# Performance work log

Hardware: AMD Instinct MI355X
Metric: run time of the kernel (lower is better)

Reference implementation:

```python
"""Hybrid decoder layer (Hymba-style parallel head groups) over all positions at once.

Each layer:
  u = RMSNorm(h)
  one combined input projection of u -> columns partitioned into
    mLSTM group (4 heads): q, k (short causal conv + SiLU), v, output gate o, input gate i, forget gate f
    dilated sliding-window attention group (8 heads): q, k, v (QK-norm + rotary)
  mLSTM: chunkwise-parallel matrix memory with exponential input gate, sigmoid forget gate, max stabiliser
  attention: every head evaluates the three causal dilated patterns (128,1),(512,4),(2048,16);
             the three outputs are combined per position weighted by their softmax denominators
  concat(mLSTM heads, attention heads) -> one output projection -> residual
  u2 = RMSNorm(h); SwiGLU FFN -> residual

Inputs: x (BATCH, SEQ, D_MODEL) float32 plus per-layer parameters stacked over DEPTH.
Output: (BATCH, SEQ, D_MODEL).
"""
import jax
import jax.numpy as jnp
from jax import lax
import numpy as np

D_MODEL = 2048
BATCH = 2
SEQ = 4096
DEPTH = 1

M_HEADS = 4
A_HEADS = 8
M_V_DIM = D_MODEL // 2 // M_HEADS
M_QK_DIM = M_V_DIM // 2
A_HEAD_DIM = D_MODEL // 2 // A_HEADS
M_CHUNK = 64
CONV_WIDTH = 4
GATE_CAP = 15.0
ATTN_PATTERNS = ((128, 1), (512, 4), (2048, 16))
ROPE_THETA = 10000.0
NORM_EPS = 1e-6
D_FF = ((8 * D_MODEL + 3 * 256 - 1) // (3 * 256)) * 256
M_QK_WIDTH = M_HEADS * M_QK_DIM
M_V_WIDTH = M_HEADS * M_V_DIM
A_WIDTH = A_HEADS * A_HEAD_DIM
MIX_WIDTH = M_V_WIDTH + A_WIDTH
SPLIT_SIZES = (M_QK_WIDTH, M_QK_WIDTH, M_V_WIDTH, M_V_WIDTH, M_HEADS, M_HEADS, A_WIDTH, A_WIDTH, A_WIDTH)
IN_WIDTH = 2 * M_QK_WIDTH + 2 * M_V_WIDTH + 2 * M_HEADS + 3 * A_WIDTH


def rms_norm(x, w):
    xf = x.astype(jnp.float32)
    y = xf * lax.rsqrt(jnp.mean(xf * xf, axis=-1, keepdims=True) + NORM_EPS)
    return y * w.astype(jnp.float32)


def to_heads(t, n_heads):
    b, s, _ = t.shape
    return t.reshape(b, s, n_heads, -1).transpose(0, 2, 1, 3)


def from_heads(t):
    b, h, s, d = t.shape
    return t.transpose(0, 2, 1, 3).reshape(b, s, h * d)


def soft_cap(z):
    return GATE_CAP * jnp.tanh(z / GATE_CAP)


def causal_short_conv(x, w, b):
    k_width = w.shape[0]
    s = x.shape[1]
    xp = jnp.pad(x, ((0, 0), (k_width - 1, 0), (0, 0)))
    y = b
    for j in range(k_width):
        y = y + w[j] * xp[:, j:j + s]
    return y


def rope_tables(s, dim):
    inv_freq = ROPE_THETA ** (-jnp.arange(0, dim, 2, dtype=jnp.float32) / dim)
    ang = jnp.arange(s, dtype=jnp.float32)[:, None] * inv_freq[None, :]
    return jnp.cos(ang), jnp.sin(ang)


def apply_rope(x, cos, sin):
    half = x.shape[-1] // 2
    x1, x2 = x[..., :half], x[..., half:]
    return jnp.concatenate([x1 * cos - x2 * sin, x2 * cos + x1 * sin], axis=-1)


def mlstm_chunkwise(q, k, v, i_pre, f_pre):
    """q,k (B,H,S,Dk), v (B,H,S,Dv), i_pre/f_pre (B,H,S) -> h (B,H,S,Dv), all float32."""
    b, h, s, dk = q.shape
    dv = v.shape[-1]
    L = M_CHUNK
    nc = s // L
    q = q.reshape(b, h, nc, L, dk) * (dk ** -0.5)
    k = k.reshape(b, h, nc, L, dk)
    v = v.reshape(b, h, nc, L, dv)
    log_i = i_pre.reshape(b, h, nc, L)
    log_f = jax.nn.log_sigmoid(f_pre).reshape(b, h, nc, L)
    cum_f = jnp.cumsum(log_f, axis=-1)
    g = cum_f[..., -1]
    a = g[..., None] - cum_f + log_i
    m_loc = jnp.max(a, axis=-1)
    w_state = jnp.exp(a - m_loc[..., None])
    kv_c = jnp.einsum('bhcl,bhcld,bhcle->bhcde', w_state, k, v)
    n_c = jnp.einsum('bhcl,bhcld->bhcd', w_state, k)

    def step(carry, inp):
        c_st, n_st, m_st = carry
        kv, nn, ml, gg = inp
        m_new = jnp.maximum(gg + m_st, ml)
        s_old = jnp.exp(gg + m_st - m_new)
        s_new = jnp.exp(ml - m_new)
        c_new = s_old[..., None, None] * c_st + s_new[..., None, None] * kv
        n_new = s_old[..., None] * n_st + s_new[..., None] * nn
        return (c_new, n_new, m_new), (c_st, n_st, m_st)

    init = (jnp.zeros((b, h, dk, dv), jnp.float32), jnp.zeros((b, h, dk), jnp.float32),
            jnp.zeros((b, h), jnp.float32))
    xs = (jnp.moveaxis(kv_c, 2, 0), jnp.moveaxis(n_c, 2, 0), jnp.moveaxis(m_loc, 2, 0), jnp.moveaxis(g, 2, 0))
    _, (c_prev, n_prev, m_prev) = lax.scan(step, init, xs)
    c_prev = jnp.moveaxis(c_prev, 0, 2)
    n_prev = jnp.moveaxis(n_prev, 0, 2)
    m_prev = jnp.moveaxis(m_prev, 0, 2)

    causal = jnp.tril(jnp.ones((L, L), dtype=bool))
    d_log = cum_f[..., :, None] - cum_f[..., None, :] + log_i[..., None, :]
    d_log = jnp.where(causal, d_log, -jnp.inf)
    inter_log = cum_f + m_prev[..., None]
    m_t = jnp.maximum(inter_log, jnp.max(d_log, axis=-1))
    p_intra = jnp.exp(d_log - m_t[..., None])
    w_inter = jnp.exp(inter_log - m_t)
    s_qk = jnp.einsum('bhctd,bhcsd->bhcts', q, k) * p_intra
    num = (w_inter[..., None] * jnp.einsum('bhctd,bhcde->bhcte', q, c_prev)
           + jnp.einsum('bhcts,bhcse->bhcte', s_qk, v))
    den = w_inter * jnp.einsum('bhctd,bhcd->bhct', q, n_prev) + jnp.sum(s_qk, axis=-1)
    out = num / jnp.maximum(jnp.abs(den), jnp.exp(-m_t))[..., None]
    return out.reshape(b, h, s, dv)


def dilated_window_attention(q, k, v, window, dilation):
    """Causal: query t attends to t, t-d, ..., t-window. q,k,v (B,H,S,Dh) float32.
    Returns output (B,H,S,Dh) and log softmax denominator (B,H,S)."""
    b, h, s, dh = q.shape
    w_sub = window // dilation
    L = s // dilation
    nb = -(-L // w_sub)
    lp = nb * w_sub

    def to_sub(t):
        t = t.reshape(b, h, L, dilation, dh).transpose(0, 1, 3, 2, 4)
        return jnp.pad(t, ((0, 0), (0, 0), (0, 0), (0, lp - L), (0, 0)))

    def band(t):
        t = jnp.pad(t, ((0, 0), (0, 0), (0, 0), (w_sub, 0), (0, 0))).reshape(b, h, dilation, nb + 1, w_sub, dh)
        return jnp.concatenate([t[:, :, :, :-1], t[:, :, :, 1:]], axis=4)

    qb = to_sub(q).reshape(b, h, dilation, nb, w_sub, dh)
    kb = band(to_sub(k))
    vb = band(to_sub(v))
    scores = jnp.einsum('bhrnqd,bhrnkd->bhrnqk', qb, kb) * (dh ** -0.5)
    qi = jnp.arange(w_sub)[:, None]
    kj = jnp.arange(2 * w_sub)[None, :]
    blk = jnp.arange(nb)[:, None, None]
    dist = qi + w_sub - kj
    valid = (dist >= 0) & (dist <= w_sub) & (blk * w_sub + kj - w_sub >= 0)
    scores = jnp.where(valid, scores, -jnp.inf)
    m = jnp.max(scores, axis=-1, keepdims=True)
    p = jnp.exp(scores - m)
    den = jnp.sum(p, axis=-1)
    o = jnp.einsum('bhrnqk,bhrnkd->bhrnqd', p, vb) / den[..., None]
    lse = m[..., 0] + jnp.log(den)
    o = o.reshape(b, h, dilation, lp, dh)[:, :, :, :L].transpose(0, 1, 3, 2, 4).reshape(b, h, s, dh)
    lse = lse.reshape(b, h, dilation, lp)[:, :, :, :L].transpose(0, 1, 3, 2).reshape(b, h, s)
    return o, lse


def setup_inputs(seed: int = 0) -> dict:
    key = jax.random.key(seed)
    ks = jax.random.split(key, 20)
    f32 = jnp.float32

    def nrm(k, shape, scale):
        return jax.random.normal(k, shape, f32) * scale

    return {
        "x": nrm(ks[0], (BATCH, SEQ, D_MODEL), 1.0),
        "norm1_w": 1.0 + nrm(ks[1], (DEPTH, D_MODEL), 0.02),
        "w_in": nrm(ks[2], (DEPTH, D_MODEL, IN_WIDTH), D_MODEL ** -0.5),
        "conv_w": nrm(ks[3], (DEPTH, CONV_WIDTH, 2 * M_QK_WIDTH), CONV_WIDTH ** -0.5),
        "conv_b": nrm(ks[4], (DEPTH, 2 * M_QK_WIDTH), 0.01),
        "igate_b": nrm(ks[5], (DEPTH, M_HEADS), 0.1),
        "fgate_b": jnp.linspace(3.0, 6.0, M_HEADS, dtype=f32) + nrm(ks[6], (DEPTH, M_HEADS), 0.1),
        "q_norm_w": 1.0 + nrm(ks[7], (DEPTH, A_HEAD_DIM), 0.02),
        "k_norm_w": 1.0 + nrm(ks[8], (DEPTH, A_HEAD_DIM), 0.02),
        "mlstm_norm_w": 1.0 + nrm(ks[9], (DEPTH, M_HEADS, M_V_DIM), 0.02),
        "attn_norm_w": 1.0 + nrm(ks[10], (DEPTH, A_HEADS, A_HEAD_DIM), 0.02),
        "w_out": nrm(ks[11], (DEPTH, MIX_WIDTH, D_MODEL), MIX_WIDTH ** -0.5),
        "norm2_w": 1.0 + nrm(ks[12], (DEPTH, D_MODEL), 0.02),
        "w_gate": nrm(ks[13], (DEPTH, D_MODEL, D_FF), D_MODEL ** -0.5),
        "w_up": nrm(ks[14], (DEPTH, D_MODEL, D_FF), D_MODEL ** -0.5),
        "w_down": nrm(ks[15], (DEPTH, D_FF, D_MODEL), D_FF ** -0.5),
    }


def reference(x, norm1_w, w_in, conv_w, conv_b, igate_b, fgate_b, q_norm_w, k_norm_w,
              mlstm_norm_w, attn_norm_w, w_out, norm2_w, w_gate, w_up, w_down):
    dtype = x.dtype
    s = x.shape[1]
    cos, sin = rope_tables(s, A_HEAD_DIM)
    split_points = np.cumsum(SPLIT_SIZES)[:-1].tolist()
    h = x
    for l in range(DEPTH):
        u = rms_norm(h, norm1_w[l]).astype(dtype)
        proj = jnp.matmul(u, w_in[l]).astype(jnp.float32)
        mq, mk, mv, mo, mi, mf, aq, ak, av = jnp.split(proj, split_points, axis=-1)

        qk = jax.nn.silu(causal_short_conv(jnp.concatenate([mq, mk], axis=-1),
                                           conv_w[l].astype(jnp.float32), conv_b[l].astype(jnp.float32)))
        mq, mk = qk[..., :M_QK_WIDTH], qk[..., M_QK_WIDTH:]
        i_pre = soft_cap(mi + igate_b[l].astype(jnp.float32)).transpose(0, 2, 1)
        f_pre = soft_cap(mf + fgate_b[l].astype(jnp.float32)).transpose(0, 2, 1)
        hm = mlstm_chunkwise(to_heads(mq, M_HEADS), to_heads(mk, M_HEADS), to_heads(mv, M_HEADS), i_pre, f_pre)
        hm = rms_norm(hm, mlstm_norm_w[l][:, None, :])
        hm = from_heads(hm) * jax.nn.sigmoid(mo)

        qa = apply_rope(rms_norm(to_heads(aq, A_HEADS), q_norm_w[l]), cos, sin)
        ka = apply_rope(rms_norm(to_heads(ak, A_HEADS), k_norm_w[l]), cos, sin)
        va = to_heads(av, A_HEADS)
        outs = []
        lses = []
        for window, dilation in ATTN_PATTERNS:
            o_p, lse_p = dilated_window_attention(qa, ka, va, window, dilation)
            outs.append(o_p)
            lses.append(lse_p)
        alpha = jax.nn.softmax(jnp.stack(lses, axis=0), axis=0)
        ha = jnp.einsum('pbhs,pbhsd->bhsd', alpha, jnp.stack(outs, axis=0))
        ha = from_heads(rms_norm(ha, attn_norm_w[l][:, None, :]))

        mix = jnp.concatenate([hm, ha], axis=-1).astype(dtype)
        h = h + jnp.matmul(mix, w_out[l])

        u2 = rms_norm(h, norm2_w[l]).astype(dtype)
        ff = jax.nn.silu(jnp.matmul(u2, w_gate[l])) * jnp.matmul(u2, w_up[l])
        h = h + jnp.matmul(ff, w_down[l])
    return h.astype(dtype)
```

## Files before the change

### kernel.hip

```cpp
#include <hip/hip_runtime.h>
#include <cstdio>
#include <cstdint>

#define LAS __attribute__((address_space(3)))
#define GAS __attribute__((address_space(1)))
typedef unsigned short bf16;
typedef short bf16x8 __attribute__((ext_vector_type(8)));
typedef short s16x4 __attribute__((ext_vector_type(4)));
typedef float f32x4 __attribute__((ext_vector_type(4)));
typedef float f32x2 __attribute__((ext_vector_type(2)));
typedef unsigned u32x4 __attribute__((ext_vector_type(4)));
typedef unsigned u32x2 __attribute__((ext_vector_type(2)));
typedef __bf16 bf16x2_t __attribute__((ext_vector_type(2)));

constexpr int BATCH = 2, SEQ = 4096, DM = 2048, MTOK = BATCH * SEQ;
constexpr int INW = 6152, NPROJ = 6144, DFF = 5632, NGU = 2 * DFF;
constexpr int PC_MQ = 0, PC_MK = 512, PC_MO = 1024, PC_MV = 2048, PC_AQ = 3072, PC_AK = 4096, PC_AV = 5120;
constexpr float NORM_EPS = 1e-6f;
constexpr int NWAVES = 8;

constexpr size_t MiB = 1u << 20;
constexpr size_t WS_CTL = 0, CTL_ZERO_BYTES = 1 * MiB;
constexpr size_t WS_GLI = 1 * MiB;
constexpr size_t WS_GLF = WS_GLI + 128 * 1024;
// ... 362 lines not shown
        const int l = rr + 32 * half, t = c * 64 + l;
        float y[8];
#pragma unroll
        for (int e = 0; e < 8; ++e) y[e] = bb[e];
#pragma unroll
        for (int j = 0; j < 4; ++j) { const int tt = t - 3 + j;
            if (tt >= 0) { const u32x4 raw = *(const u32x4*)(proj + (size_t)(b * SEQ + tt) * NPROJ + col0 + cc); float x[8]; unpack8(raw, x);
#pragma unroll
                for (int e = 0; e < 8; ++e) y[e] += w[j][e] * x[e]; } }
        float sc = rscale;
        if (ROWW) sc *= __shfl(wlane, l);
#pragma unroll
        for (int e = 0; e < 8; ++e) y[e] = y[e] / (1.0f + __expf(-y[e])) * sc;
        *(LAS u32x4*)(tile + l * 288 + cc * 2) = pack8(y);
    }
}
__device__ __forceinline__ void v_tile(const bf16* proj, int b, int c, int h, LAS unsigned char* tile, int tid) {
#pragma unroll
    for (int p = 0; p < 4; ++p) { const int row = p * 16 + (tid >> 5), ch = tid & 31;
        const u32x4 v = *(const u32x4*)(proj + (size_t)(b * SEQ + c * 64 + row) * NPROJ + PC_MV + h * 256 + ch * 8);
        *(LAS u32x4*)(tile + row * 544 + ch * 16) = v; }
}

template <bool FINAL>
__device__ __forceinline__ void attn_unit(bf16* proj, const float* rcos, const float* rsin, const float* qnw, const float* anw, int b, int h, int d, int r, int n,
                                          LAS unsigned char* lds, bf16* po0, float* pl0, bf16* po1, float* pl1, int tid, int lane, int wave, bool dry) {
    const int j = lane & 15, g = lane >> 4, qp = j >> 2, p = lane & 3;
    const int qi = 16 * wave + j;
    const int tq = (128 * n + qi) * d + r;
    bf16* qrow = proj + (size_t)(b * SEQ + tq) * NPROJ + PC_AQ + h * 128;
    const int srow = tid >> 4, sch = tid & 15;
    const bf16* kcol = proj + (size_t)b * SEQ * NPROJ + PC_AK + h * 128 + sch * 8;
    const bf16* vcol = kcol + (PC_AV - PC_AK);
    const int kt0 = (n == 0) ? 4 : 0;
    const int sub0 = 128 * (n - 1) + srow;
    u32x4 rk[3], rv[3];
#define AT_ISSUE(t) do { if ((t) < 8) { const size_t tok_ = (size_t)((sub0 + 32 * (t)) * d + r); rk[(t) % 3] = *(const u32x4*)(kcol + tok_ * NPROJ); rv[(t) % 3] = *(const u32x4*)(vcol + tok_ * NPROJ); } } while (0)
#define AT_WRITE(t) do { LAS unsigned char* Kn_ = lds + ((t) & 1) * 18432; *(LAS u32x4*)(Kn_ + srow * 288 + sch * 16) = rk[(t) % 3]; *(LAS u32x4*)(Kn_ + 9216 + srow * 288 + sch * 16) = rv[(t) % 3]; } while (0)
#define WG_BAR() do { asm volatile("s_waitcnt lgkmcnt(0)" ::: "memory"); __builtin_amdgcn_s_barrier(); asm volatile("" ::: "memory"); } while (0)
    if (kt0 == 0) { AT_ISSUE(0); AT_ISSUE(1); AT_ISSUE(2); } else { AT_ISSUE(4); AT_ISSUE(5); AT_ISSUE(6); }
    bf16x8 qf[4];
    {
        float q[4][8]; float ss = 0.f;
#pragma unroll
        for (int ks = 0; ks < 4; ++ks) { const u32x4 raw = *(const u32x4*)(qrow + 32 * ks + 8 * g); unpack8(raw, q[ks]);
#pragma unroll
            for (int e = 0; e < 8; ++e) ss += q[ks][e] * q[ks][e]; }
        ss += __shfl_xor(ss, 16); ss += __shfl_xor(ss, 32);
        const float rq = 1.0f / sqrtf(ss * (1.0f / 128.0f) + NORM_EPS);
#pragma unroll
        for (int ks = 0; ks < 2; ++ks) {
            const int c0 = 32 * ks + 8 * g;
#pragma unroll
            for (int e4 = 0; e4 < 2; ++e4) {
                const f32x4 cs = *(const f32x4*)(rcos + tq * 64 + c0 + 4 * e4), sn = *(const f32x4*)(rsin + tq * 64 + c0 + 4 * e4);
                const f32x4 w1 = *(const f32x4*)(qnw + c0 + 4 * e4), w2 = *(const f32x4*)(qnw + 64 + c0 + 4 * e4);
#pragma unroll
                for (int e = 0; e < 4; ++e) { const float y1 = q[ks][4 * e4 + e] * rq * w1[e], y2 = q[ks + 2][4 * e4 + e] * rq * w2[e];
                    q[ks][4 * e4 + e] = y1 * cs[e] - y2 * sn[e]; q[ks + 2][4 * e4 + e] = y2 * cs[e] + y1 * sn[e]; }
            }
        }
#pragma unroll
        for (int ks = 0; ks < 4; ++ks) { const u32x4 w = pack8(q[ks]); qf[ks] = __builtin_bit_cast(bf16x8, w); }
    }
    if (kt0 == 0) AT_WRITE(0); else AT_WRITE(4);
    WG_BAR();
    float m_run = -1e30f, l_run = 0.f;
    f32x4 o[8];
#pragma unroll
    for (int nf = 0; nf < 8; ++nf) o[nf] = (f32x4){0.f, 0.f, 0.f, 0.f};
    const float SC = 0.08838834764831845f * 1.4426950408889634f;
    const float NEG = -__builtin_inff();
    const int wlo = wave >> 1;
#define AT_STEP(kt) do { if ((kt) >= kt0) { \
        LAS unsigned char* Kt = lds + ((kt) & 1) * 18432; LAS unsigned char* Vt = Kt + 9216; \
        AT_ISSUE((kt) + 3); \
        if ((kt) >= wlo && (kt) <= wlo + 4) { \
            f32x4 s0 = {0.f, 0.f, 0.f, 0.f}, s1 = {0.f, 0.f, 0.f, 0.f}; \
            _Pragma("unroll") for (int ks = 0; ks < 4; ++ks) { \
                const bf16x8 k0 = *(const LAS bf16x8*)(Kt + j * 288 + (32 * ks + 8 * g) * 2), k1 = *(const LAS bf16x8*)(Kt + (16 + j) * 288 + (32 * ks + 8 * g) * 2); \
                s0 = MFMA16(k0, qf[ks], s0); s1 = MFMA16(k1, qf[ks], s1); } \
            float x[8]; float tmax = NEG; \
            _Pragma("unroll") for (int e = 0; e < 8; ++e) { const int kj = 32 * (kt) + 16 * (e >> 2) + 4 * g + (e & 3); const float sv = (e < 4) ? s0[e & 3] : s1[e & 3]; \
                const bool valid = (kj >= qi) && (kj <= qi + 128); \
                x[e] = valid ? sv * SC : NEG; tmax = fmaxf(tmax, x[e]); } \
            tmax = fmaxf(tmax, __shfl_xor(tmax, 16)); tmax = fmaxf(tmax, __shfl_xor(tmax, 32)); \
            const float m_new = fmaxf(m_run, tmax); \
            const float alpha = __builtin_amdgcn_exp2f(m_run - m_new); \
            float ps = 0.f; \
            _Pragma("unroll") for (int e = 0; e < 8; ++e) { x[e] = __builtin_amdgcn_exp2f(x[e] - m_new); ps += x[e]; } \
            l_run = l_run * alpha + ps; m_run = m_new; \
            _Pragma("unroll") for (int nf = 0; nf < 8; ++nf) o[nf] = o[nf] * alpha; \
            const u32x4 pw = pack8(x); const bf16x8 pb = __builtin_bit_cast(bf16x8, pw); \
            _Pragma("unroll") for (int nf = 0; nf < 8; ++nf) { \
                const s16x4 a0 = vtr(Vt + (4 * g + qp) * 288 + (16 * nf + 4 * p) * 2), a1 = vtr(Vt + (16 + 4 * g + qp) * 288 + (16 * nf + 4 * p) * 2); \
                o[nf] = MFMA16(cat4(a0, a1), pb, o[nf]); } \
        } \
        if ((kt) + 1 < 8) AT_WRITE((kt) + 1); \
        WG_BAR(); } } while (0)
    AT_STEP(0); AT_STEP(1); AT_STEP(2); AT_STEP(3); AT_STEP(4); AT_STEP(5); AT_STEP(6); AT_STEP(7);
#undef AT_STEP
#undef AT_ISSUE
#undef AT_WRITE
    l_run += __shfl_xor(l_run, 16); l_run += __shfl_xor(l_run, 32);
    const float inv = 1.0f / l_run;
    const float lse2 = m_run + __log2f(l_run);
    const size_t trow = (size_t)(b * SEQ + tq);
    if (!FINAL) {
#pragma unroll
        for (int nf = 0; nf < 8; ++nf) { const f32x4 v = o[nf] * inv; u32x2 ww; ww.x = cvtpk(v[0], v[1]); ww.y = cvtpk(v[2], v[3]);
            if (!dry) *(u32x2*)(po0 + trow * 1024 + h * 128 + 16 * nf + 4 * g) = ww; }
        if (g == 0 && !dry) pl0[trow * 8 + h] = lse2;
    } else {
        const float l0 = pl0[trow * 8 + h], l1 = pl1[trow * 8 + h];
        const float M = fmaxf(lse2, fmaxf(l0, l1));
        const float w0 = __builtin_amdgcn_exp2f(l0 - M), w1 = __builtin_amdgcn_exp2f(l1 - M), wc = __builtin_amdgcn_exp2f(lse2 - M);
        const float wi_ = 1.0f / (w0 + w1 + wc); const float c0 = w0 * wi_, c1 = w1 * wi_, cc = wc * wi_ * inv;
        float ss = 0.f;
#pragma unroll
        for (int nf = 0; nf < 8; ++nf) { const int e = h * 128 + 16 * nf + 4 * g;
            const u32x2 a0 = *(const u32x2*)(po0 + trow * 1024 + e), a1 = *(const u32x2*)(po1 + trow * 1024 + e);
            f32x4 v = o[nf] * cc;
            v[0] += c0 * bf_lo(a0.x) + c1 * bf_lo(a1.x); v[1] += c0 * bf_hi(a0.x) + c1 * bf_hi(a1.x); v[2] += c0 * bf_lo(a0.y) + c1 * bf_lo(a1.y); v[3] += c0 * bf_hi(a0.y) + c1 * bf_hi(a1.y);
            o[nf] = v; ss += (v[0] * v[0] + v[1] * v[1]) + (v[2] * v[2] + v[3] * v[3]); }
        ss += __shfl_xor(ss, 16); ss += __shfl_xor(ss, 32);
        const float rn = 1.0f / sqrtf(ss * (1.0f / 128.0f) + NORM_EPS);
#pragma unroll
        for (int nf = 0; nf < 8; ++nf) { const int e = 16 * nf + 4 * g; const f32x4 w = *(const f32x4*)(anw + h * 128 + e); const f32x4 v = o[nf] * rn * w;
            u32x2 ww; ww.x = cvtpk(v[0], v[1]); ww.y = cvtpk(v[2], v[3]); if (!dry) *(u32x2*)(qrow + e) = ww; }
    }
}

#ifndef PROBE_PHASE
#define PROBE_PHASE -1
#endif
#define REP_BEGIN(k) for (int rep_ = (PROBE_PHASE == (k)) ? 0 : 1; rep_ < 2; ++rep_) { const bool dry = (rep_ == 0) && (a.dry != 0); (void)dry; \
    int tid = threadIdx.x; asm volatile("" : "+v"(tid)); const int lane = tid & 63, wave = __builtin_amdgcn_readfirstlane(tid >> 6); \
    const int gw = vcu * NWAVES + wave, gt = vcu * (NWAVES * 64) + tid; (void)lane; (void)wave; (void)gw; (void)gt;
#define REP_END }

__global__ void __launch_bounds__(NWAVES * 64, 2) hymba_fwd(Args a) {
    extern __shared__ __attribute__((aligned(16))) unsigned char lds_raw[];
    LAS unsigned char* lds = (LAS unsigned char*)lds_raw;
    volatile LAS unsigned* MISC = (volatile LAS unsigned*)(lds + MISC_OFF);
    const int tid = threadIdx.x, lane = tid & 63, wave = __builtin_amdgcn_readfirstlane(tid >> 6);
    const int G = gridDim.x; const int bx = blockIdx.x; const int vcu = (G % 8 == 0) ? (bx % 8) * (G / 8) + bx / 8 : bx;
    unsigned char* ws = a.ws;
    unsigned* ctl = (unsigned*)(ws + WS_CTL);
    float* gli = (float*)(ws + WS_GLI); float* glf = (float*)(ws + WS_GLF); float* sumsq = (float*)(ws + WS_SUMSQ);
    float* msc_g = (float*)(ws + WS_MSC); float* msc_ml = msc_g + 512; float* msc_mp = msc_g + 1024;
    float* ncb = (float*)(ws + WS_NC);
    float* rcos = (float*)(ws + WS_COS); float* rsin = (float*)(ws + WS_SIN);
// ... 63 lines not shown
            for (int gi = 0; gi < 8; ++gi) { float t = 0.f;
#pragma unroll
                for (int j = 0; j < 8; ++j) { const f32x4 w4 = *(const LAS f32x4*)(wg + gi * DM + 256 * j + 4 * lane); t += (v[j][0] * w4[0] + v[j][1] * w4[1]) + (v[j][2] * w4[2] + v[j][3] * w4[3]); }
                t = wave_sum(t); z = (lane == gi) ? t : z; }
            if (lane < 8) {
                const int hh = lane & 3;
                if (lane < 4) { gli[m * 4 + hh] = 15.0f * tanhf((z + a.igate_b[hh]) * (1.0f / 15.0f)); }
                else { const float fp = 15.0f * tanhf((z + a.fgate_b[hh]) * (1.0f / 15.0f)); glf[m * 4 + hh] = -log1pf(expf(-fp)); }
            }
        }
    REP_END
    xcd_barrier(bar);

    REP_BEGIN(1)
        pg8::Gemm g{Ub, WinT, MTOK, NPROJ, DM, DM}; pg8::StaticOrder S; S.init(MTOK, NPROJ, G, bx);
        pg8::EpiBf16 E{proj, NPROJ};
        pg8::gemm_phase<pg8::EpiBf16, true>(lds, g, S, E);
    REP_END
    xcd_barrier(bar);

    REP_BEGIN(2)
        {
            const int c0 = 4 * (tid & 15), rstride = NGT >> 4;
            const f32x4 w1 = *(const f32x4*)(a.k_norm_w + c0), w2 = *(const f32x4*)(a.k_norm_w + 64 + c0);
            for (int idx0 = gt >> 4; idx0 < MTOK * 8; idx0 += 4 * rstride) {
                u32x2 r1[4], r2[4]; f32x4 cs[4], sn[4];
#pragma unroll
                for (int q = 0; q < 4; ++q) { const int idx = idx0 + q * rstride;
                    if (idx < MTOK * 8) { const int m = idx >> 3, hh = idx & 7, pos = m & (SEQ - 1); const bf16* kp = proj + (size_t)m * NPROJ + PC_AK + hh * 128;
                        r1[q] = *(const u32x2*)(kp + c0); r2[q] = *(const u32x2*)(kp + 64 + c0); cs[q] = *(const f32x4*)(rcos + pos * 64 + c0); sn[q] = *(const f32x4*)(rsin + pos * 64 + c0); } }
#pragma unroll
                for (int q = 0; q < 4; ++q) { const int idx = idx0 + q * rstride;
                    if (idx < MTOK * 8) { const int m = idx >> 3, hh = idx & 7; bf16* kp = proj + (size_t)m * NPROJ + PC_AK + hh * 128;
                        float x1[4] = {bf_lo(r1[q].x), bf_hi(r1[q].x), bf_lo(r1[q].y), bf_hi(r1[q].y)}, x2[4] = {bf_lo(r2[q].x), bf_hi(r2[q].x), bf_lo(r2[q].y), bf_hi(r2[q].y)};
                        float ss = 0.f;
#pragma unroll
                        for (int e = 0; e < 4; ++e) ss += x1[e] * x1[e] + x2[e] * x2[e];
                        ss += __shfl_xor(ss, 1); ss += __shfl_xor(ss, 2); ss += __shfl_xor(ss, 4); ss += __shfl_xor(ss, 8);
                        const float rk = 1.0f / sqrtf(ss * (1.0f / 128.0f) + NORM_EPS);
                        float o1[4], o2[4];
#pragma unroll
                        for (int e = 0; e < 4; ++e) { const float y1 = x1[e] * rk * w1[e], y2 = x2[e] * rk * w2[e]; o1[e] = y1 * cs[q][e] - y2 * sn[q][e]; o2[e] = y2 * cs[q][e] + y1 * sn[q][e]; }
                        u32x2 wv; wv.x = cvtpk(o1[0], o1[1]); wv.y = cvtpk(o1[2], o1[3]); if (!dry) *(u32x2*)(kp + c0) = wv;
                        wv.x = cvtpk(o2[0], o2[1]); wv.y = cvtpk(o2[2], o2[3]); if (!dry) *(u32x2*)(kp + 64 + c0) = wv; } }
            }
        }
        LAS unsigned char* KW = lds; LAS unsigned char* VT = lds + 18432;
        const int g = lane >> 4, qp = (lane & 15) >> 2, p = lane & 3;
        for (int u = vcu; u < 512; u += G) {
            const int b = u >> 8, h = (u >> 6) & 3, c = u & 63;
            const int tok = b * SEQ + c * 64 + lane;
            const float li = gli[tok * 4 + h], lf = glf[tok * 4 + h];
            const float cf = scan_add64(lf, lane);
            const float gsum = __shfl(cf, 63);
            const float av = gsum - cf + li;
            const float ml = wave_max(av);
            const float wst = __expf(av - ml);
            if (tid == 0) { msc_g[u] = gsum; msc_ml[u] = ml; }
            conv_tile<true>(proj, a.conv_w, a.conv_b, b, c, PC_MK + h * 128, 512 + h * 128, 1.0f, wst, KW, tid);
            v_tile(proj, b, c, h, VT, tid);
            __syncthreads();
            f32x4 acc[8][2];
#pragma unroll
            for (int df = 0; df < 8; ++df) { acc[df][0] = (f32x4){0.f, 0.f, 0.f, 0.f}; acc[df][1] = (f32x4){0.f, 0.f, 0.f, 0.f}; }
#pragma unroll
            for (int kk = 0; kk < 2; ++kk) {
                bf16x8 bfr[2];
// ... 42 lines not shown
            }
        }
        for (int id = gt; id < 8 * 128; id += NGT) {
            const int bh = id >> 7, dd = id & 127; float n = 0.f, m = 0.f;
            float* nb_ = ncb + (size_t)bh * 64 * 128 + dd;
#pragma unroll 1
            for (int cb = 0; cb < 64; cb += 32) {
                float xv[32];
#pragma unroll
                for (int i = 0; i < 32; ++i) xv[i] = nb_[(cb + i) * 128];
#pragma unroll
                for (int i = 0; i < 32; ++i) {
                    const float gg = sg[bh * 64 + cb + i], ml = sml[bh * 64 + cb + i];
                    const float mn = fmaxf(gg + m, ml), so = __expf(gg + m - mn), sn = __expf(ml - mn);
                    if (!dry) nb_[(cb + i) * 128] = n;
                    if (dd == 0) msc_mp[bh * 64 + cb + i] = m;
                    n = so * n + sn * xv[i]; m = mn;
                }
            }
        }
        __syncthreads();
    REP_END
    REP_BEGIN(4)
        for (int u = vcu; u < 1024; u += G) {
            int d, b, h, r, n;
            if (u < 512) { d = 4; b = u >> 8; h = (u >> 5) & 7; r = (u >> 3) & 3; n = u & 7; }
            else { const int v = u - 512; d = 16; b = v >> 8; h = (v >> 5) & 7; r = (v >> 1) & 15; n = (v ^ b) & 1; }
            attn_unit<false>(proj, rcos, rsin, a.q_norm_w, a.attn_norm_w, b, h, d, r, n, lds, (d == 4) ? op0 : op1, (d == 4) ? pl0 : pl1, nullptr, nullptr, tid, lane, wave, dry);
        }
    REP_END
    xcd_barrier(bar);

    REP_BEGIN(5)
        LAS unsigned char* QT = lds; LAS unsigned char* KT = lds + 18432; LAS unsigned char* VT = lds + 36864;
        LAS float* NP = (LAS float*)(lds + 71680); LAS float* XCH = (LAS float*)(lds + 72192);
        const int j = lane & 15, g = lane >> 4, qp = j >> 2, p = lane & 3;
        const int tf = wave & 3, eh = wave >> 2;
        for (int u = vcu; u < 512; u += G) {
            const int b = u >> 8, h = (u >> 6) & 3, c = u & 63;
            const int tok = b * SEQ + c * 64 + lane;
            const float li = gli[tok * 4 + h], lf = glf[tok * 4 + h];
            const float cf = scan_add64(lf, lane);
            const float bvec = li - cf;
            const float pm = scan_max64(bvec, lane);
            const float mprev = msc_mp[u];
            const float Mv = fmaxf(mprev, pm);
            const float wiv = __expf(mprev - Mv), emtv = __expf(-cf - Mv);
            const bf16* cp = kvT + ((size_t)u * 256 + 128 * eh + j) * 128 + 8 * g;
            bf16x8 cpre[4][4];
#pragma unroll
            for (int ef = 0; ef < 4; ++ef)
// ... 50 lines not shown
            qn += __shfl_xor(qn, 16); qn += __shfl_xor(qn, 32);
            rowsum += __shfl_xor(rowsum, 16); rowsum += __shfl_xor(rowsum, 32);
            const float den = wi_t * qn + rowsum;
            const float dinv = 1.0f / fmaxf(fabsf(den), emt_t);
            float ssq = 0.f;
#pragma unroll
            for (int ef = 0; ef < 8; ++ef) { ai[ef] = (ae[ef] * wi_t + ai[ef]) * dinv; ssq += (ai[ef][0] * ai[ef][0] + ai[ef][1] * ai[ef][1]) + (ai[ef][2] * ai[ef][2] + ai[ef][3] * ai[ef][3]); }
            ssq += __shfl_xor(ssq, 16); ssq += __shfl_xor(ssq, 32);
            if (g == 0) XCH[eh * 64 + t] = ssq;
            __syncthreads();
            const float rn = 1.0f / sqrtf((XCH[t] + XCH[64 + t]) * (1.0f / 256.0f) + NORM_EPS);
            bf16* orow = proj + (size_t)(b * SEQ + c * 64 + t) * NPROJ;
#pragma unroll
            for (int ef = 0; ef < 8; ++ef) { const int e = 128 * eh + 16 * ef + 4 * g;
                const f32x4 nw = *(const f32x4*)(a.mlstm_norm_w + h * 256 + e);
                const u32x2 mo = *(const u32x2*)(orow + PC_MO + h * 256 + e);
                const float mof[4] = {bf_lo(mo.x), bf_hi(mo.x), bf_lo(mo.y), bf_hi(mo.y)};
                float r4[4];
#pragma unroll
                for (int e2 = 0; e2 < 4; ++e2) r4[e2] = ai[ef][e2] * rn * nw[e2] / (1.0f + __expf(-mof[e2]));
                u32x2 w; w.x = cvtpk(r4[0], r4[1]); w.y = cvtpk(r4[2], r4[3]); if (!dry) *(u32x2*)(orow + PC_MV + h * 256 + e) = w; }
            __syncthreads();
        }
        for (int u = vcu; u < 512; u += G) {
            const int b = u >> 8, h = (u >> 5) & 7, n = u & 31;
            attn_unit<true>(proj, rcos, rsin, a.q_norm_w, a.attn_norm_w, b, h, 1, 0, n, lds, op0, pl0, op1, pl1, tid, lane, wave, dry);
        }
    REP_END
    xcd_barrier(bar);

    REP_BEGIN(6)
        pg8::Gemm g{proj + PC_MV, WoutT, MTOK, DM, DM, NPROJ}; pg8::StaticOrder S; S.init(MTOK, DM, G, bx);
        pg8::EpiRes1 E{a.x, a.out, H1b, sumsq, DM, dry};
        pg8::gemm_phase<pg8::EpiRes1, false>(lds, g, S, E);
    REP_END
    xcd_barrier(bar);

    REP_BEGIN(7)
        pg8::Gemm g{H1b, WguT, MTOK, NGU, DM, DM}; pg8::StaticOrder S; S.init(MTOK, NGU, G, bx);
        pg8::EpiSwiGLU E{FF, DFF, sumsq};
        pg8::gemm_phase<pg8::EpiSwiGLU, true>(lds, g, S, E);
        if (rep_ == 1) {
            const int nfull = (MTOK / 256) * (NGU / 256) - 5 * G;
            const int nidle = G - nfull;
            if (G == 256 ? (bx >= nfull) : true) {
                LAS float* scr = (LAS float*)(lds + wave * 16384);
                constexpr int I_DN = (DFF / 64) * (DM / 32);
                const int w0 = (G == 256) ? (bx - nfull) * NWAVES + wave : gw, nw = (G == 256) ? nidle * NWAVES : NGW;
                for (int it = w0; it < I_DN; it += nw) { const int nblk = DM / 32, kb = it / nblk, nb = it % nblk;
// ... 34 lines not shown
```

Baseline: 983.3 us.

## Pair attention units per workgroup, two query tiles per wave, hoist Q norm+rope

```diff
diff --git a/kernel.hip b/kernel.hip
--- a/kernel.hip
+++ b/kernel.hip
@@ -408,112 +408,134 @@
         *(LAS u32x4*)(tile + row * 544 + ch * 16) = v; }
 }
 
+__device__ __forceinline__ void q_prep(const bf16* qrow, const float* rcos, const float* rsin, const float* qnw, int tq, int g, bf16x8 (&qf)[4]) {
+    float q[4][8]; float ss = 0.f;
+#pragma unroll
+    for (int ks = 0; ks < 4; ++ks) { const u32x4 raw = *(const u32x4*)(qrow + 32 * ks + 8 * g); unpack8(raw, q[ks]);
+#pragma unroll
+        for (int e = 0; e < 8; ++e) ss += q[ks][e] * q[ks][e]; }
+    ss += __shfl_xor(ss, 16); ss += __shfl_xor(ss, 32);
+    const float rq = 1.0f / sqrtf(ss * (1.0f / 128.0f) + NORM_EPS);
+#pragma unroll
+    for (int ks = 0; ks < 2; ++ks) {
+        const int c0 = 32 * ks + 8 * g;
+#pragma unroll
+        for (int e4 = 0; e4 < 2; ++e4) {
+            const f32x4 cs = *(const f32x4*)(rcos + tq * 64 + c0 + 4 * e4), sn = *(const f32x4*)(rsin + tq * 64 + c0 + 4 * e4);
+            const f32x4 w1 = *(const f32x4*)(qnw + c0 + 4 * e4), w2 = *(const f32x4*)(qnw + 64 + c0 + 4 * e4);
+#pragma unroll
+            for (int e = 0; e < 4; ++e) { const float y1 = q[ks][4 * e4 + e] * rq * w1[e], y2 = q[ks + 2][4 * e4 + e] * rq * w2[e];
+                q[ks][4 * e4 + e] = y1 * cs[e] - y2 * sn[e]; q[ks + 2][4 * e4 + e] = y2 * cs[e] + y1 * sn[e]; }
+        }
+    }
+#pragma unroll
+    for (int ks = 0; ks < 4; ++ks) { const u32x4 w = pack8(q[ks]); qf[ks] = __builtin_bit_cast(bf16x8, w); }
+}
+struct AUnit { int b, h, d, r, n; bf16* po0; float* pl0; };
 template <bool FINAL>
-__device__ __forceinline__ void attn_unit(bf16* proj, const float* rcos, const float* rsin, const float* qnw, const float* anw, int b, int h, int d, int r, int n,
-                                          LAS unsigned char* lds, bf16* po0, float* pl0, bf16* po1, float* pl1, int tid, int lane, int wave, bool dry) {
+__device__ __forceinline__ void attn_pair(bf16* proj, const float* rcos, const float* rsin, const float* qnw, const float* anw, const AUnit& ua, const AUnit& ub,
+                                          LAS unsigned char* lds_all, bf16* po1, float* pl1, int tid_in, bool dry) {
+    int tid = tid_in; asm volatile("" : "+v"(tid));
+    const int lane = tid & 63, wave = __builtin_amdgcn_readfirstlane(tid >> 6);
+    const int team = wave >> 2, w4 = wave & 3;
+    const int b = team ? ub.b : ua.b, h = team ? ub.h : ua.h, d = team ? ub.d : ua.d, r = team ? ub.r : ua.r, n = team ? ub.n : ua.n;
+    bf16* po0 = team ? ub.po0 : ua.po0; float* pl0 = team ? ub.pl0 : ua.pl0;
+    LAS unsigned char* lds = lds_all + team * 36864;
     const int j = lane & 15, g = lane >> 4, qp = j >> 2, p = lane & 3;
-    const int qi = 16 * wave + j;
-    const int tq = (128 * n + qi) * d + r;
-    bf16* qrow = proj + (size_t)(b * SEQ + tq) * NPROJ + PC_AQ + h * 128;
-    const int srow = tid >> 4, sch = tid & 15;
+    const int tt = tid & 255, srow = tt >> 4, sch = tt & 15;
     const bf16* kcol = proj + (size_t)b * SEQ * NPROJ + PC_AK + h * 128 + sch * 8;
     const bf16* vcol = kcol + (PC_AV - PC_AK);
     const int kt0 = (n == 0) ? 4 : 0;
     const int sub0 = 128 * (n - 1) + srow;
-    u32x4 rk[3], rv[3];
-#define AT_ISSUE(t) do { if ((t) < 8) { const size_t tok_ = (size_t)((sub0 + 32 * (t)) * d + r); rk[(t) % 3] = *(const u32x4*)(kcol + tok_ * NPROJ); rv[(t) % 3] = *(const u32x4*)(vcol + tok_ * NPROJ); } } while (0)
-#define AT_WRITE(t) do { LAS unsigned char* Kn_ = lds + ((t) & 1) * 18432; *(LAS u32x4*)(Kn_ + srow * 288 + sch * 16) = rk[(t) % 3]; *(LAS u32x4*)(Kn_ + 9216 + srow * 288 + sch * 16) = rv[(t) % 3]; } while (0)
+    u32x4 rk[2][2], rv[2][2];
+#define AT_ISSUE(set, t) do { if ((t) < 8) { _Pragma("unroll") for (int hh_ = 0; hh_ < 2; ++hh_) { const size_t tok_ = (size_t)((sub0 + 32 * (t) + 16 * hh_) * d + r); \
+        rk[set][hh_] = *(const u32x4*)(kcol + tok_ * NPROJ); rv[set][hh_] = *(const u32x4*)(vcol + tok_ * NPROJ); } } } while (0)
+#define AT_WRITE(set, t) do { LAS unsigned char* Kn_ = lds + ((t) & 1) * 18432; _Pragma("unroll") for (int hh_ = 0; hh_ < 2; ++hh_) { \
+        *(LAS u32x4*)(Kn_ + (srow + 16 * hh_) * 288 + sch * 16) = rk[set][hh_]; *(LAS u32x4*)(Kn_ + 9216 + (srow + 16 * hh_) * 288 + sch * 16) = rv[set][hh_]; } } while (0)
 #define WG_BAR() do { asm volatile("s_waitcnt lgkmcnt(0)" ::: "memory"); __builtin_amdgcn_s_barrier(); asm volatile("" ::: "memory"); } while (0)
-    if (kt0 == 0) { AT_ISSUE(0); AT_ISSUE(1); AT_ISSUE(2); } else { AT_ISSUE(4); AT_ISSUE(5); AT_ISSUE(6); }
-    bf16x8 qf[4];
-    {
-        float q[4][8]; float ss = 0.f;
-#pragma unroll
-        for (int ks = 0; ks < 4; ++ks) { const u32x4 raw = *(const u32x4*)(qrow + 32 * ks + 8 * g); unpack8(raw, q[ks]);
-#pragma unroll
-            for (int e = 0; e < 8; ++e) ss += q[ks][e] * q[ks][e]; }
-        ss += __shfl_xor(ss, 16); ss += __shfl_xor(ss, 32);
-        const float rq = 1.0f / sqrtf(ss * (1.0f / 128.0f) + NORM_EPS);
-#pragma unroll
-        for (int ks = 0; ks < 2; ++ks) {
-            const int c0 = 32 * ks + 8 * g;
-#pragma unroll
-            for (int e4 = 0; e4 < 2; ++e4) {
-                const f32x4 cs = *(const f32x4*)(rcos + tq * 64 + c0 + 4 * e4), sn = *(const f32x4*)(rsin + tq * 64 + c0 + 4 * e4);
-                const f32x4 w1 = *(const f32x4*)(qnw + c0 + 4 * e4), w2 = *(const f32x4*)(qnw + 64 + c0 + 4 * e4);
-#pragma unroll
-                for (int e = 0; e < 4; ++e) { const float y1 = q[ks][4 * e4 + e] * rq * w1[e], y2 = q[ks + 2][4 * e4 + e] * rq * w2[e];
-                    q[ks][4 * e4 + e] = y1 * cs[e] - y2 * sn[e]; q[ks + 2][4 * e4 + e] = y2 * cs[e] + y1 * sn[e]; }
-            }
-        }
-#pragma unroll
-        for (int ks = 0; ks < 4; ++ks) { const u32x4 w = pack8(q[ks]); qf[ks] = __builtin_bit_cast(bf16x8, w); }
-    }
-    if (kt0 == 0) AT_WRITE(0); else AT_WRITE(4);
+    AT_ISSUE(0, kt0); AT_ISSUE(1, kt0 + 1);
+    bf16x8 qf[2][4]; int qi[2]; int tq[2];
+    qi[0] = 32 * w4 + j; qi[1] = qi[0] + 16; tq[0] = (128 * n + qi[0]) * d + r; tq[1] = (128 * n + qi[1]) * d + r;
+#pragma unroll
+    for (int gi = 0; gi < 2; ++gi) { const bf16* qrow = proj + (size_t)(b * SEQ + tq[gi]) * NPROJ + PC_AQ + h * 128 + 8 * g;
+#pragma unroll
+        for (int ks = 0; ks < 4; ++ks) qf[gi][ks] = *(const bf16x8*)(qrow + 32 * ks); }
+    AT_WRITE(0, kt0);
+    for (int kb_ = 0; kb_ < kt0; ++kb_) WG_BAR();
     WG_BAR();
-    float m_run = -1e30f, l_run = 0.f;
-    f32x4 o[8];
-#pragma unroll
-    for (int nf = 0; nf < 8; ++nf) o[nf] = (f32x4){0.f, 0.f, 0.f, 0.f};
+    float m_run[2] = {-1e30f, -1e30f}, l_run[2] = {0.f, 0.f};
+    f32x4 o[2][8];
+#pragma unroll
+    for (int gi = 0; gi < 2; ++gi)
+#pragma unroll
+        for (int nf = 0; nf < 8; ++nf) o[gi][nf] = (f32x4){0.f, 0.f, 0.f, 0.f};
     const float SC = 0.08838834764831845f * 1.4426950408889634f;
     const float NEG = -__builtin_inff();
-    const int wlo = wave >> 1;
-#define AT_STEP(kt) do { if ((kt) >= kt0) { \
+#define AT_STEP(kt, setn, setw) do { \
         LAS unsigned char* Kt = lds + ((kt) & 1) * 18432; LAS unsigned char* Vt = Kt + 9216; \
-        AT_ISSUE((kt) + 3); \
-        if ((kt) >= wlo && (kt) <= wlo + 4) { \
-            f32x4 s0 = {0.f, 0.f, 0.f, 0.f}, s1 = {0.f, 0.f, 0.f, 0.f}; \
+        AT_ISSUE(setn, (kt) + 2); \
+        if ((kt) >= w4 && (kt) <= w4 + 4) { \
+            f32x4 sA[2], sB[2]; sA[0] = (f32x4){0.f, 0.f, 0.f, 0.f}; sA[1] = sA[0]; sB[0] = sA[0]; sB[1] = sA[0]; \
             _Pragma("unroll") for (int ks = 0; ks < 4; ++ks) { \
                 const bf16x8 k0 = *(const LAS bf16x8*)(Kt + j * 288 + (32 * ks + 8 * g) * 2), k1 = *(const LAS bf16x8*)(Kt + (16 + j) * 288 + (32 * ks + 8 * g) * 2); \
-                s0 = MFMA16(k0, qf[ks], s0); s1 = MFMA16(k1, qf[ks], s1); } \
-            float x[8]; float tmax = NEG; \
-            _Pragma("unroll") for (int e = 0; e < 8; ++e) { const int kj = 32 * (kt) + 16 * (e >> 2) + 4 * g + (e & 3); const float sv = (e < 4) ? s0[e & 3] : s1[e & 3]; \
-                const bool valid = (kj >= qi) && (kj <= qi + 128); \
-                x[e] = valid ? sv * SC : NEG; tmax = fmaxf(tmax, x[e]); } \
-            tmax = fmaxf(tmax, __shfl_xor(tmax, 16)); tmax = fmaxf(tmax, __shfl_xor(tmax, 32)); \
-            const float m_new = fmaxf(m_run, tmax); \
-            const float alpha = __builtin_amdgcn_exp2f(m_run - m_new); \
-            float ps = 0.f; \
-            _Pragma("unroll") for (int e = 0; e < 8; ++e) { x[e] = __builtin_amdgcn_exp2f(x[e] - m_new); ps += x[e]; } \
-            l_run = l_run * alpha + ps; m_run = m_new; \
-            _Pragma("unroll") for (int nf = 0; nf < 8; ++nf) o[nf] = o[nf] * alpha; \
-            const u32x4 pw = pack8(x); const bf16x8 pb = __builtin_bit_cast(bf16x8, pw); \
+                sA[0] = MFMA16(k0, qf[0][ks], sA[0]); sB[0] = MFMA16(k1, qf[0][ks], sB[0]); sA[1] = MFMA16(k0, qf[1][ks], sA[1]); sB[1] = MFMA16(k1, qf[1][ks], sB[1]); } \
+            bf16x8 pb[2]; \
+            _Pragma("unroll") for (int gi = 0; gi < 2; ++gi) { \
+                const f32x4 s0 = sA[gi], s1 = sB[gi]; \
+                float x[8]; float tmax = NEG; \
+                _Pragma("unroll") for (int e = 0; e < 8; ++e) { const int kj = 32 * (kt) + 16 * (e >> 2) + 4 * g + (e & 3); const float sv = (e < 4) ? s0[e & 3] : s1[e & 3]; \
+                    const bool valid = (kj >= qi[gi]) && (kj <= qi[gi] + 128); \
+                    x[e] = valid ? sv * SC : NEG; tmax = fmaxf(tmax, x[e]); } \
+                tmax = fmaxf(tmax, __shfl_xor(tmax, 16)); tmax = fmaxf(tmax, __shfl_xor(tmax, 32)); \
+                const float m_new = fmaxf(m_run[gi], tmax); \
+                const float alpha = __builtin_amdgcn_exp2f(m_run[gi] - m_new); \
+                float ps = 0.f; \
+                _Pragma("unroll") for (int e = 0; e < 8; ++e) { x[e] = __builtin_amdgcn_exp2f(x[e] - m_new); ps += x[e]; } \
+                l_run[gi] = l_run[gi] * alpha + ps; m_run[gi] = m_new; \
+                _Pragma("unroll") for (int nf = 0; nf < 8; ++nf) o[gi][nf] = o[gi][nf] * alpha; \
+                const u32x4 pw = pack8(x); pb[gi] = __builtin_bit_cast(bf16x8, pw); } \
             _Pragma("unroll") for (int nf = 0; nf < 8; ++nf) { \
                 const s16x4 a0 = vtr(Vt + (4 * g + qp) * 288 + (16 * nf + 4 * p) * 2), a1 = vtr(Vt + (16 + 4 * g + qp) * 288 + (16 * nf + 4 * p) * 2); \
-                o[nf] = MFMA16(cat4(a0, a1), pb, o[nf]); } \
+                const bf16x8 vf = cat4(a0, a1); \
+                o[0][nf] = MFMA16(vf, pb[0], o[0][nf]); o[1][nf] = MFMA16(vf, pb[1], o[1][nf]); } \
         } \
-        if ((kt) + 1 < 8) AT_WRITE((kt) + 1); \
-        WG_BAR(); } } while (0)
-    AT_STEP(0); AT_STEP(1); AT_STEP(2); AT_STEP(3); AT_STEP(4); AT_STEP(5); AT_STEP(6); AT_STEP(7);
+        if ((kt) + 1 < 8) AT_WRITE(setw, (kt) + 1); \
+        WG_BAR(); } while (0)
+#pragma unroll 1
+    for (int kt = kt0; kt < 8; kt += 2) { AT_STEP(kt, 0, 1); AT_STEP(kt + 1, 1, 0); }
 #undef AT_STEP
 #undef AT_ISSUE
 #undef AT_WRITE
-    l_run += __shfl_xor(l_run, 16); l_run += __shfl_xor(l_run, 32);
-    const float inv = 1.0f / l_run;
-    const float lse2 = m_run + __log2f(l_run);
-    const size_t trow = (size_t)(b * SEQ + tq);
-    if (!FINAL) {
-#pragma unroll
-        for (int nf = 0; nf < 8; ++nf) { const f32x4 v = o[nf] * inv; u32x2 ww; ww.x = cvtpk(v[0], v[1]); ww.y = cvtpk(v[2], v[3]);
-            if (!dry) *(u32x2*)(po0 + trow * 1024 + h * 128 + 16 * nf + 4 * g) = ww; }
-        if (g == 0 && !dry) pl0[trow * 8 + h] = lse2;
-    } else {
-        const float l0 = pl0[trow * 8 + h], l1 = pl1[trow * 8 + h];
-        const float M = fmaxf(lse2, fmaxf(l0, l1));
-        const float w0 = __builtin_amdgcn_exp2f(l0 - M), w1 = __builtin_amdgcn_exp2f(l1 - M), wc = __builtin_amdgcn_exp2f(lse2 - M);
-        const float wi_ = 1.0f / (w0 + w1 + wc); const float c0 = w0 * wi_, c1 = w1 * wi_, cc = wc * wi_ * inv;
-        float ss = 0.f;
-#pragma unroll
-        for (int nf = 0; nf < 8; ++nf) { const int e = h * 128 + 16 * nf + 4 * g;
-            const u32x2 a0 = *(const u32x2*)(po0 + trow * 1024 + e), a1 = *(const u32x2*)(po1 + trow * 1024 + e);
-            f32x4 v = o[nf] * cc;
-            v[0] += c0 * bf_lo(a0.x) + c1 * bf_lo(a1.x); v[1] += c0 * bf_hi(a0.x) + c1 * bf_hi(a1.x); v[2] += c0 * bf_lo(a0.y) + c1 * bf_lo(a1.y); v[3] += c0 * bf_hi(a0.y) + c1 * bf_hi(a1.y);
-            o[nf] = v; ss += (v[0] * v[0] + v[1] * v[1]) + (v[2] * v[2] + v[3] * v[3]); }
-        ss += __shfl_xor(ss, 16); ss += __shfl_xor(ss, 32);
-        const float rn = 1.0f / sqrtf(ss * (1.0f / 128.0f) + NORM_EPS);
-#pragma unroll
-        for (int nf = 0; nf < 8; ++nf) { const int e = 16 * nf + 4 * g; const f32x4 w = *(const f32x4*)(anw + h * 128 + e); const f32x4 v = o[nf] * rn * w;
-            u32x2 ww; ww.x = cvtpk(v[0], v[1]); ww.y = cvtpk(v[2], v[3]); if (!dry) *(u32x2*)(qrow + e) = ww; }
+#pragma unroll
+    for (int gi = 0; gi < 2; ++gi) {
+        float lr = l_run[gi]; lr += __shfl_xor(lr, 16); lr += __shfl_xor(lr, 32);
+        const float inv = 1.0f / lr;
+        const float lse2 = m_run[gi] + __log2f(lr);
+        const size_t trow = (size_t)(b * SEQ + tq[gi]);
+        if (!FINAL) {
+#pragma unroll
+            for (int nf = 0; nf < 8; ++nf) { const f32x4 v = o[gi][nf] * inv; u32x2 ww; ww.x = cvtpk(v[0], v[1]); ww.y = cvtpk(v[2], v[3]);
+                if (!dry) *(u32x2*)(po0 + trow * 1024 + h * 128 + 16 * nf + 4 * g) = ww; }
+            if (g == 0 && !dry) pl0[trow * 8 + h] = lse2;
+        } else {
+            bf16* qrow = proj + trow * NPROJ + PC_AQ + h * 128;
+            const float l0 = pl0[trow * 8 + h], l1 = pl1[trow * 8 + h];
+            const float M = fmaxf(lse2, fmaxf(l0, l1));
+            const float w0 = __builtin_amdgcn_exp2f(l0 - M), w1 = __builtin_amdgcn_exp2f(l1 - M), wc = __builtin_amdgcn_exp2f(lse2 - M);
+            const float wi_ = 1.0f / (w0 + w1 + wc); const float c0 = w0 * wi_, c1 = w1 * wi_, cc = wc * wi_ * inv;
+            float ss = 0.f;
+#pragma unroll
+            for (int nf = 0; nf < 8; ++nf) { const int e = h * 128 + 16 * nf + 4 * g;
+                const u32x2 a0 = *(const u32x2*)(po0 + trow * 1024 + e), a1 = *(const u32x2*)(po1 + trow * 1024 + e);
+                f32x4 v = o[gi][nf] * cc;
+                v[0] += c0 * bf_lo(a0.x) + c1 * bf_lo(a1.x); v[1] += c0 * bf_hi(a0.x) + c1 * bf_hi(a1.x); v[2] += c0 * bf_lo(a0.y) + c1 * bf_lo(a1.y); v[3] += c0 * bf_hi(a0.y) + c1 * bf_hi(a1.y);
+                o[gi][nf] = v; ss += (v[0] * v[0] + v[1] * v[1]) + (v[2] * v[2] + v[3] * v[3]); }
+            ss += __shfl_xor(ss, 16); ss += __shfl_xor(ss, 32);
+            const float rn = 1.0f / sqrtf(ss * (1.0f / 128.0f) + NORM_EPS);
+#pragma unroll
+            for (int nf = 0; nf < 8; ++nf) { const int e = 16 * nf + 4 * g; const f32x4 w = *(const f32x4*)(anw + h * 128 + e); const f32x4 v = o[gi][nf] * rn * w;
+                u32x2 ww; ww.x = cvtpk(v[0], v[1]); ww.y = cvtpk(v[2], v[3]); if (!dry) *(u32x2*)(qrow + e) = ww; }
+        }
     }
 }
 
@@ -623,27 +645,30 @@
     REP_BEGIN(2)
         {
             const int c0 = 4 * (tid & 15), rstride = NGT >> 4;
-            const f32x4 w1 = *(const f32x4*)(a.k_norm_w + c0), w2 = *(const f32x4*)(a.k_norm_w + 64 + c0);
-            for (int idx0 = gt >> 4; idx0 < MTOK * 8; idx0 += 4 * rstride) {
-                u32x2 r1[4], r2[4]; f32x4 cs[4], sn[4];
-#pragma unroll
-                for (int q = 0; q < 4; ++q) { const int idx = idx0 + q * rstride;
-                    if (idx < MTOK * 8) { const int m = idx >> 3, hh = idx & 7, pos = m & (SEQ - 1); const bf16* kp = proj + (size_t)m * NPROJ + PC_AK + hh * 128;
-                        r1[q] = *(const u32x2*)(kp + c0); r2[q] = *(const u32x2*)(kp + 64 + c0); cs[q] = *(const f32x4*)(rcos + pos * 64 + c0); sn[q] = *(const f32x4*)(rsin + pos * 64 + c0); } }
-#pragma unroll
-                for (int q = 0; q < 4; ++q) { const int idx = idx0 + q * rstride;
-                    if (idx < MTOK * 8) { const int m = idx >> 3, hh = idx & 7; bf16* kp = proj + (size_t)m * NPROJ + PC_AK + hh * 128;
-                        float x1[4] = {bf_lo(r1[q].x), bf_hi(r1[q].x), bf_lo(r1[q].y), bf_hi(r1[q].y)}, x2[4] = {bf_lo(r2[q].x), bf_hi(r2[q].x), bf_lo(r2[q].y), bf_hi(r2[q].y)};
-                        float ss = 0.f;
-#pragma unroll
-                        for (int e = 0; e < 4; ++e) ss += x1[e] * x1[e] + x2[e] * x2[e];
-                        ss += __shfl_xor(ss, 1); ss += __shfl_xor(ss, 2); ss += __shfl_xor(ss, 4); ss += __shfl_xor(ss, 8);
-                        const float rk = 1.0f / sqrtf(ss * (1.0f / 128.0f) + NORM_EPS);
-                        float o1[4], o2[4];
-#pragma unroll
-                        for (int e = 0; e < 4; ++e) { const float y1 = x1[e] * rk * w1[e], y2 = x2[e] * rk * w2[e]; o1[e] = y1 * cs[q][e] - y2 * sn[q][e]; o2[e] = y2 * cs[q][e] + y1 * sn[q][e]; }
-                        u32x2 wv; wv.x = cvtpk(o1[0], o1[1]); wv.y = cvtpk(o1[2], o1[3]); if (!dry) *(u32x2*)(kp + c0) = wv;
-                        wv.x = cvtpk(o2[0], o2[1]); wv.y = cvtpk(o2[2], o2[3]); if (!dry) *(u32x2*)(kp + 64 + c0) = wv; } }
+            for (int which = 0; which < 2; ++which) {
+                const float* nw = which ? a.k_norm_w : a.q_norm_w; const int colb = which ? PC_AK : PC_AQ;
+                const f32x4 w1 = *(const f32x4*)(nw + c0), w2 = *(const f32x4*)(nw + 64 + c0);
+                for (int idx0 = gt >> 4; idx0 < MTOK * 8; idx0 += 4 * rstride) {
+                    u32x2 r1[4], r2[4]; f32x4 cs[4], sn[4];
+#pragma unroll
+                    for (int q = 0; q < 4; ++q) { const int idx = idx0 + q * rstride;
+                        if (idx < MTOK * 8) { const int m = idx >> 3, hh = idx & 7, pos = m & (SEQ - 1); const bf16* kp = proj + (size_t)m * NPROJ + colb + hh * 128;
+                            r1[q] = *(const u32x2*)(kp + c0); r2[q] = *(const u32x2*)(kp + 64 + c0); cs[q] = *(const f32x4*)(rcos + pos * 64 + c0); sn[q] = *(const f32x4*)(rsin + pos * 64 + c0); } }
+#pragma unroll
+                    for (int q = 0; q < 4; ++q) { const int idx = idx0 + q * rstride;
+                        if (idx < MTOK * 8) { const int m = idx >> 3, hh = idx & 7; bf16* kp = proj + (size_t)m * NPROJ + colb + hh * 128;
+                            float x1[4] = {bf_lo(r1[q].x), bf_hi(r1[q].x), bf_lo(r1[q].y), bf_hi(r1[q].y)}, x2[4] = {bf_lo(r2[q].x), bf_hi(r2[q].x), bf_lo(r2[q].y), bf_hi(r2[q].y)};
+                            float ss = 0.f;
+#pragma unroll
+                            for (int e = 0; e < 4; ++e) ss += x1[e] * x1[e] + x2[e] * x2[e];
+                            ss += __shfl_xor(ss, 1); ss += __shfl_xor(ss, 2); ss += __shfl_xor(ss, 4); ss += __shfl_xor(ss, 8);
+                            const float rk = 1.0f / sqrtf(ss * (1.0f / 128.0f) + NORM_EPS);
+                            float o1[4], o2[4];
+#pragma unroll
+                            for (int e = 0; e < 4; ++e) { const float y1 = x1[e] * rk * w1[e], y2 = x2[e] * rk * w2[e]; o1[e] = y1 * cs[q][e] - y2 * sn[q][e]; o2[e] = y2 * cs[q][e] + y1 * sn[q][e]; }
+                            u32x2 wv; wv.x = cvtpk(o1[0], o1[1]); wv.y = cvtpk(o1[2], o1[3]); if (!dry) *(u32x2*)(kp + c0) = wv;
+                            wv.x = cvtpk(o2[0], o2[1]); wv.y = cvtpk(o2[2], o2[3]); if (!dry) *(u32x2*)(kp + 64 + c0) = wv; } }
+                }
             }
         }
         LAS unsigned char* KW = lds; LAS unsigned char* VT = lds + 18432;
@@ -732,11 +757,11 @@
         __syncthreads();
     REP_END
     REP_BEGIN(4)
-        for (int u = vcu; u < 1024; u += G) {
-            int d, b, h, r, n;
-            if (u < 512) { d = 4; b = u >> 8; h = (u >> 5) & 7; r = (u >> 3) & 3; n = u & 7; }
-            else { const int v = u - 512; d = 16; b = v >> 8; h = (v >> 5) & 7; r = (v >> 1) & 15; n = (v ^ b) & 1; }
-            attn_unit<false>(proj, rcos, rsin, a.q_norm_w, a.attn_norm_w, b, h, d, r, n, lds, (d == 4) ? op0 : op1, (d == 4) ? pl0 : pl1, nullptr, nullptr, tid, lane, wave, dry);
+        for (int pidx = vcu; pidx < 512; pidx += G) {
+            AUnit ua, ub;
+            { const int u = pidx; ua = AUnit{u >> 8, (u >> 5) & 7, 4, (u >> 3) & 3, u & 7, op0, pl0}; }
+            { const int v = pidx; const int bb = v >> 8; ub = AUnit{bb, (v >> 5) & 7, 16, (v >> 1) & 15, (v ^ bb) & 1, op1, pl1}; }
+            attn_pair<false>(proj, rcos, rsin, a.q_norm_w, a.attn_norm_w, ua, ub, lds, nullptr, nullptr, tid, dry);
         }
     REP_END
     xcd_barrier(bar);
@@ -833,9 +858,9 @@
                 u32x2 w; w.x = cvtpk(r4[0], r4[1]); w.y = cvtpk(r4[2], r4[3]); if (!dry) *(u32x2*)(orow + PC_MV + h * 256 + e) = w; }
             __syncthreads();
         }
-        for (int u = vcu; u < 512; u += G) {
-            const int b = u >> 8, h = (u >> 5) & 7, n = u & 31;
-            attn_unit<true>(proj, rcos, rsin, a.q_norm_w, a.attn_norm_w, b, h, 1, 0, n, lds, op0, pl0, op1, pl1, tid, lane, wave, dry);
+        for (int pidx = vcu; pidx < 256; pidx += G) {
+            const AUnit ua{0, (pidx >> 5) & 7, 1, 0, pidx & 31, op0, pl0}, ub{1, (pidx >> 5) & 7, 1, 0, pidx & 31, op0, pl0};
+            attn_pair<true>(proj, rcos, rsin, a.q_norm_w, a.attn_norm_w, ua, ub, lds, op1, pl1, tid, dry);
         }
     REP_END
     xcd_barrier(bar);
```

Measured after the change: 966.7 us. Within noise of the previous version (-1.7%).
